# Kernel optimization log

Hardware: AMD Instinct MI355X
Metric: run time of the kernel (lower is better)

## Reference

```python
"""Hybrid bidirectional encoder trunk (Hymba-style parallel head groups), DEPTH layers.

Per layer (post-norm, DeepNorm residual scaling alpha=(2*DEPTH)^(1/4), adaLN conditioning):
  x <- LN_a(alpha*x + 0.5*(1+g1)*SwiGLU_1(x*(1+s1)+b1))
  x <- LN_b(alpha*x + (1+g2)*W_out[RMS(attn_group) | RMS(hyena_group)])
       (both groups read h = x*(1+s2)+b2 through one combined input projection)
  x <- LN_c(alpha*x + 0.5*(1+g3)*SwiGLU_2(x*(1+s3)+b3))
attn group: windowed GQA (|i-j|<=128) in banded 128-blocks, learned per-head sink logit,
            partial rotary (first quarter of head dims, theta=5e5).
hyena group: order-2 Hyena, centred width-3 short conv, two-sided implicit long filter
            (forward + backward lags, each from an FFN over sinusoidal features x decay window),
            applied with rfft/irfft padded to 2L.
Inputs: x_prompt (BATCH,SEQ,D), x_sample (DEC_BATCH,DEC_SEQ,D), c_prompt (BATCH,D), c_sample (DEC_BATCH,D).
Outputs: (y_prompt (BATCH,SEQ,D), y_sample (DEC_BATCH,DEC_SEQ,D)).
"""
import math
import jax, jax.numpy as jnp
from jax import lax

D_MODEL = 1024
BATCH = 16
SEQ = 4096
DEPTH = 4
DEC_BATCH = 16
DEC_SEQ = 2048

D_MIX = D_MODEL
D_ATTN = D_MIX // 2
D_HY = D_MIX - D_ATTN
HEAD_DIM = 64
N_Q_HEADS = D_ATTN // HEAD_DIM
N_KV_HEADS = 2
GQA_GROUP = N_Q_HEADS // N_KV_HEADS
KV_WIDTH = N_KV_HEADS * HEAD_DIM
ROT_DIM = HEAD_DIM // 4
ROPE_THETA = 500000.0
WINDOW = 128
BLOCK = 128
HY_ORDER = 2
SHORT_K = 3
FILTER_EMB = 33
FILTER_HID = 64
DECAY_TARGET = 1e-2
FAST_DECAY_PCT = 0.3
SLOW_DECAY_PCT = 1.5
D_FF = 2816
N_IN = D_ATTN + 2 * KV_WIDTH + (HY_ORDER + 1) * D_HY
N_MOD = 9
ALPHA = float((2 * DEPTH) ** 0.25)
BETA = float((8 * DEPTH) ** -0.25)
LN_EPS = 1e-5
RMS_EPS = 1e-6


def _layer_norm(x, g, b):
    xf = x.astype(jnp.float32)
    mu = xf.mean(-1, keepdims=True)
    var = jnp.square(xf - mu).mean(-1, keepdims=True)
    return ((xf - mu) * lax.rsqrt(var + LN_EPS) * g.astype(jnp.float32) + b.astype(jnp.float32)).astype(x.dtype)


def _rms_norm(x, g):
    xf = x.astype(jnp.float32)
    ms = jnp.square(xf).mean(-1, keepdims=True)
    return (xf * lax.rsqrt(ms + RMS_EPS) * g.astype(jnp.float32)).astype(x.dtype)


def _swiglu(h, wi, wo):
    g, u = jnp.split(h @ wi, 2, axis=-1)
    return (jax.nn.silu(g) * u) @ wo


def _partial_rope(x, L):
    inv = ROPE_THETA ** (-jnp.arange(0, ROT_DIM, 2, dtype=jnp.float32) / ROT_DIM)
    ang = jnp.arange(L, dtype=jnp.float32)[:, None] * inv[None]
    cos = jnp.cos(ang)[None, :, None, :]
    sin = jnp.sin(ang)[None, :, None, :]
    xr = x[..., :ROT_DIM].astype(jnp.float32)
    x1, x2 = xr[..., : ROT_DIM // 2], xr[..., ROT_DIM // 2:]
    rot = jnp.concatenate([x1 * cos - x2 * sin, x2 * cos + x1 * sin], axis=-1)
    return jnp.concatenate([rot.astype(x.dtype), x[..., ROT_DIM:]], axis=-1)


def _window_attention(q, k, v, sink):
    B, L = q.shape[0], q.shape[1]
    nb = L // BLOCK
    pad = ((0, 0), (BLOCK, BLOCK), (0, 0), (0, 0))

    def bands(t):
        tb = jnp.pad(t, pad).reshape(B, nb + 2, BLOCK, N_KV_HEADS, HEAD_DIM)
        return jnp.concatenate([tb[:, :-2], tb[:, 1:-1], tb[:, 2:]], axis=2)

    kb, vb = bands(k), bands(v)
    qb = q.reshape(B, nb, BLOCK, N_KV_HEADS, GQA_GROUP, HEAD_DIM)
    s = jnp.einsum('bnqkgd,bnskd->bnkgqs', qb, kb, preferred_element_type=jnp.float32) * (HEAD_DIM ** -0.5)
    qpos = jnp.arange(nb)[:, None] * BLOCK + jnp.arange(BLOCK)[None]
    kpos = (jnp.arange(nb)[:, None] - 1) * BLOCK + jnp.arange(3 * BLOCK)[None]
    valid = ((jnp.abs(qpos[:, :, None] - kpos[:, None, :]) <= WINDOW)
             & (kpos[:, None, :] >= 0) & (kpos[:, None, :] < L))
    s = jnp.where(valid[None, :, None, None], s, -jnp.inf)
    sink_f = sink.astype(jnp.float32).reshape(N_KV_HEADS, GQA_GROUP)[None, None, :, :, None, None]
    m = jnp.maximum(s.max(-1, keepdims=True), sink_f)
    p = jnp.exp(s - m)
    p = p / (p.sum(-1, keepdims=True) + jnp.exp(sink_f - m))
    o = jnp.einsum('bnkgqs,bnskd->bnqkgd', p.astype(v.dtype), vb)
    return o.reshape(B, L, N_Q_HEADS * HEAD_DIM)


def _short_conv(u, w, b):
    up = jnp.pad(u, ((0, 0), (1, 1), (0, 0)))
    return up[:, :-2] * w[0] + up[:, 1:-1] * w[1] + up[:, 2:] * w[2] + b


def _hyena_filters(L, w1, b1, w2, b2, w3, b3, w4, freq, decay):
    f32 = jnp.float32
    t = jnp.linspace(0.0, 1.0, L, dtype=f32)[:, None]
    n_bands = (FILTER_EMB - 1) // 2
    w = 2.0 * math.pi * jnp.arange(L, dtype=f32)[:, None] / L
    fb = jnp.linspace(1e-4, n_bands - 1, n_bands, dtype=f32)[None]
    z = jnp.concatenate([t, jnp.cos(fb * w), -jnp.sin(fb * w)], axis=-1)
    fr = freq.astype(f32)
    h = jnp.sin(fr * (z @ w1.astype(f32) + b1.astype(f32)))
    h = jnp.sin(fr * (h @ w2.astype(f32) + b2.astype(f32)))
    h = jnp.sin(fr * (h @ w3.astype(f32) + b3.astype(f32)))
    h = (h @ w4.astype(f32)).reshape(L, 2, D_HY)
    window = jnp.exp(-t[:, :, None] * jnp.abs(decay.astype(f32))[None])
    return h * window


def _bidir_long_conv(u, filt, bias):
    L = u.shape[1]
    hf, hb = filt[:, 0], filt[:, 1]
    kern = jnp.concatenate([hf[:1] + hb[:1], hf[1:], jnp.zeros((1, D_HY), jnp.float32), hb[:0:-1]], axis=0)
    uf = u.astype(jnp.float32)
    U = jnp.fft.rfft(uf, n=2 * L, axis=1)
    K = jnp.fft.rfft(kern, n=2 * L, axis=0)
    y = jnp.fft.irfft(U * K[None], n=2 * L, axis=1)[:, :L]
    return (y + uf * bias.astype(jnp.float32)).astype(u.dtype)


def _modulate(x, shift, scale):
    return x * (1.0 + scale[:, None, :]) + shift[:, None, :]


def _trunk(x, c, ada_w, ada_b, ffn1_wi, ffn1_wo, ffn2_wi, ffn2_wo, ln_g, ln_b, w_in, w_out, sink,
           grp_norm_g, hy_conv_w, hy_conv_b, hy_w1, hy_b1, hy_w2, hy_b2, hy_w3, hy_b3, hy_w4,
           hy_freq, hy_decay, hy_bias):
    B, L = x.shape[0], x.shape[1]
    for l in range(DEPTH):
        mod = (jax.nn.silu(c) @ ada_w[l] + ada_b[l]).reshape(B, N_MOD, D_MODEL)
        h = _modulate(x, mod[:, 0], mod[:, 1])
        f = _swiglu(h, ffn1_wi[l], ffn1_wo[l])
        x = _layer_norm(ALPHA * x + 0.5 * (1.0 + mod[:, 2][:, None, :]) * f, ln_g[l, 0], ln_b[l, 0])
        h = _modulate(x, mod[:, 3], mod[:, 4])
        z = h @ w_in[l]
        q, k, v, hz = jnp.split(z, [D_ATTN, D_ATTN + KV_WIDTH, D_ATTN + 2 * KV_WIDTH], axis=-1)
        q = _partial_rope(q.reshape(B, L, N_Q_HEADS, HEAD_DIM), L)
        k = _partial_rope(k.reshape(B, L, N_KV_HEADS, HEAD_DIM), L)
        v = v.reshape(B, L, N_KV_HEADS, HEAD_DIM)
        o_attn = _window_attention(q, k, v, sink[l])
        hz = _short_conv(hz, hy_conv_w[l], hy_conv_b[l])
        x0, x1, hv = jnp.split(hz, 3, axis=-1)
        filt = _hyena_filters(L, hy_w1[l], hy_b1[l], hy_w2[l], hy_b2[l], hy_w3[l], hy_b3[l], hy_w4[l],
                              hy_freq[l], hy_decay[l])
        o_hy = _bidir_long_conv(hv * x1, filt, hy_bias[l]) * x0
        o = jnp.concatenate([_rms_norm(o_attn, grp_norm_g[l, :D_ATTN]),
                             _rms_norm(o_hy, grp_norm_g[l, D_ATTN:])], axis=-1) @ w_out[l]
        x = _layer_norm(ALPHA * x + (1.0 + mod[:, 5][:, None, :]) * o, ln_g[l, 1], ln_b[l, 1])
        h = _modulate(x, mod[:, 6], mod[:, 7])
        f = _swiglu(h, ffn2_wi[l], ffn2_wo[l])
        x = _layer_norm(ALPHA * x + 0.5 * (1.0 + mod[:, 8][:, None, :]) * f, ln_g[l, 2], ln_b[l, 2])
    return x


def setup_inputs(seed: int = 0) -> dict:
    key = jax.random.key(seed)
    ks = jax.random.split(key, 32)
    f32 = jnp.float32
    n = lambda i, shape, s: jax.random.normal(ks[i], shape, f32) * s
    base_decay = jnp.abs(jnp.linspace(math.log(DECAY_TARGET) / FAST_DECAY_PCT,
                                      math.log(DECAY_TARGET) / SLOW_DECAY_PCT, D_HY, dtype=f32))
    return {
        "x_prompt": n(0, (BATCH, SEQ, D_MODEL), 1.0),
        "x_sample": n(1, (DEC_BATCH, DEC_SEQ, D_MODEL), 1.0),
        "c_prompt": n(2, (BATCH, D_MODEL), 1.0),
        "c_sample": n(3, (DEC_BATCH, D_MODEL), 1.0),
        "ada_w": n(4, (DEPTH, D_MODEL, N_MOD * D_MODEL), 0.5 * D_MODEL ** -0.5),
        "ada_b": n(5, (DEPTH, N_MOD * D_MODEL), 0.01),
        "ffn1_wi": n(6, (DEPTH, D_MODEL, 2 * D_FF), D_MODEL ** -0.5),
        "ffn1_wo": n(7, (DEPTH, D_FF, D_MODEL), BETA * D_FF ** -0.5),
        "ffn2_wi": n(8, (DEPTH, D_MODEL, 2 * D_FF), D_MODEL ** -0.5),
        "ffn2_wo": n(9, (DEPTH, D_FF, D_MODEL), BETA * D_FF ** -0.5),
        "ln_g": 1.0 + n(10, (DEPTH, 3, D_MODEL), 0.02),
        "ln_b": n(11, (DEPTH, 3, D_MODEL), 0.02),
        "w_in": n(12, (DEPTH, D_MODEL, N_IN), D_MODEL ** -0.5),
        "w_out": n(13, (DEPTH, D_MIX, D_MODEL), BETA * D_MIX ** -0.5),
        "sink": n(14, (DEPTH, N_Q_HEADS), 1.0),
        "grp_norm_g": 1.0 + n(15, (DEPTH, D_MIX), 0.02),
        "hy_conv_w": n(16, (DEPTH, SHORT_K, (HY_ORDER + 1) * D_HY), SHORT_K ** -0.5),
        "hy_conv_b": n(17, (DEPTH, (HY_ORDER + 1) * D_HY), 0.02),
        "hy_w1": n(18, (DEPTH, FILTER_EMB, FILTER_HID), FILTER_EMB ** -0.5),
        "hy_b1": n(19, (DEPTH, FILTER_HID), 0.02),
        "hy_w2": n(20, (DEPTH, FILTER_HID, FILTER_HID), FILTER_HID ** -0.5),
        "hy_b2": n(21, (DEPTH, FILTER_HID), 0.02),
        "hy_w3": n(22, (DEPTH, FILTER_HID, FILTER_HID), FILTER_HID ** -0.5),
        "hy_b3": n(23, (DEPTH, FILTER_HID), 0.02),
        "hy_w4": n(24, (DEPTH, FILTER_HID, 2 * D_HY), FILTER_HID ** -0.5),
        "hy_freq": 1.0 + n(25, (DEPTH, FILTER_HID), 0.05),
        "hy_decay": base_decay[None, None, :] * (1.0 + n(26, (DEPTH, 2, D_HY), 0.05)),
        "hy_bias": n(27, (DEPTH, D_HY), 0.5),
    }


def reference(x_prompt, x_sample, c_prompt, c_sample, ada_w, ada_b, ffn1_wi, ffn1_wo, ffn2_wi, ffn2_wo,
              ln_g, ln_b, w_in, w_out, sink, grp_norm_g, hy_conv_w, hy_conv_b, hy_w1, hy_b1, hy_w2, hy_b2,
              hy_w3, hy_b3, hy_w4, hy_freq, hy_decay, hy_bias):
    y_prompt = _trunk(x_prompt, c_prompt, ada_w, ada_b, ffn1_wi, ffn1_wo, ffn2_wi, ffn2_wo, ln_g, ln_b,
                      w_in, w_out, sink, grp_norm_g, hy_conv_w, hy_conv_b, hy_w1, hy_b1, hy_w2, hy_b2,
                      hy_w3, hy_b3, hy_w4, hy_freq, hy_decay, hy_bias)
    y_sample = _trunk(x_sample, c_sample, ada_w, ada_b, ffn1_wi, ffn1_wo, ffn2_wi, ffn2_wo, ln_g, ln_b,
                      w_in, w_out, sink, grp_norm_g, hy_conv_w, hy_conv_b, hy_w1, hy_b1, hy_w2, hy_b2,
                      hy_w3, hy_b3, hy_w4, hy_freq, hy_decay, hy_bias)
    return (y_prompt, y_sample)
```

## Files before the change

kernel.hip:

```cpp
#include <hip/hip_runtime.h>
#include <hip/hip_cooperative_groups.h>
#include <cstdio>
#include <cstdint>
namespace cg = cooperative_groups;
__device__ __forceinline__ int ltid() { int t = threadIdx.x; asm volatile("" : "+v"(t)); return t; }
template <class T> __device__ __forceinline__ T* lptr(T* q) { int z = 0; asm volatile("" : "+s"(z)); return q + z; }
namespace pg8 {
#define PG8_LAS __attribute__((address_space(3)))
typedef unsigned short bf16_t;
typedef short bf16x8 __attribute__((ext_vector_type(8)));
typedef float f32x4 __attribute__((ext_vector_type(4)));
typedef unsigned u32x4 __attribute__((ext_vector_type(4)));
constexpr int BM = 256, BK = 64, HALF = 128, HTB = HALF * BK * 2  , STAGE_BYTES = 8 * HTB, NXCD = 8, WGM = 8;

__host__ __device__ __forceinline__ int lds_byte(int r, int c) { const int st = (r >> 4) * 2 + (c >> 5), rr = r & 15, cc = c & 31, ob = rr * 64 + cc * 2; return st * 1024 + (ob ^ (((ob >> 9) & 1) << 5)); }
__host__ __device__ __forceinline__ void stage_rc(int b, int& R, int& C) { const int st = b / 1024, sb = b % 1024, swz = sb ^ (((sb >> 9) & 1) << 5); R = (st >> 1) * 16 + swz / 64; C = (st & 1) * 32 + (swz % 64) / 2; }
__host__ __device__ __forceinline__ int perm32(int rho) { const int n = rho >> 4, i = rho & 15; return 8 * (i >> 2) + 4 * n + (i & 3); }

struct Unit { int pm, pn; };
struct Gemm { const bf16_t* A; const bf16_t* Bt; int M, N, K; };
struct StaticOrder {
    int nM, nN, nwg, G, c;
    __host__ __device__ void init(int M, int N, int G_, int c_) { nM = M / BM; nN = N / BM; nwg = nM * nN; G = G_; c = c_; }
    __host__ __device__ bool next(int i, Unit& u) const {
        const long L = (long)i * G + c; if (L >= nwg) return false;
        int wgid = (int)L; { const int q = nwg / NXCD, r = nwg % NXCD, xcd = wgid % NXCD, off = wgid / NXCD; wgid = (xcd < r ? xcd * (q + 1) : r * (q + 1) + (xcd - r) * q) + off; }
        const int nig = WGM * nN, gid = wgid / nig, fm = gid * WGM, gsz = (nM - fm) < WGM ? (nM - fm) : WGM;
        u.pm = fm + ((wgid % nig) % gsz); u.pn = (wgid % nig) / gsz; return true;
    }
    __device__ __forceinline__ void a_ready(const Unit&) const {}
    __device__ __forceinline__ void done(const Unit&) const {}
};
__device__ __forceinline__ unsigned cvt_pk_bf16(float lo, float hi) { unsigned r; asm volatile("v_cvt_pk_bf16_f32 %0, %1, %2" : "=v"(r) : "v"(lo), "v"(hi)); return r; }
struct EpiSwiGLU {
    static constexpr bool PERM = true, AFTER_DRAIN = false;
    bf16_t* O;
    __device__ __forceinline__ void operator()(const f32x4 (&acc)[2][2][4][2], const Unit& u, int wr, int wc, int fr, int fq) const {
        const int row0 = u.pm * BM + wr * 64 + fr, col0 = u.pn * 128 + wc * 32 + 8 * fq;
#pragma unroll
        for (int ai = 0; ai < 2; ++ai)
#pragma unroll
            for (int m = 0; m < 4; ++m) {
                bf16_t* p = O + (size_t)(row0 + ai * HALF + m * 16) * 2816 + col0;
                float v[8];
#pragma unroll
                for (int n = 0; n < 2; ++n)
#pragma unroll
                    for (int j = 0; j < 4; ++j) { const float g = acc[ai][0][m][n][j], uu = acc[ai][1][m][n][j]; v[n * 4 + j] = g * uu * __builtin_amdgcn_rcpf(1.0f + __expf(-g)); }
                u32x4 pk; pk[0] = cvt_pk_bf16(v[0], v[1]); pk[1] = cvt_pk_bf16(v[2], v[3]); pk[2] = cvt_pk_bf16(v[4], v[5]); pk[3] = cvt_pk_bf16(v[6], v[7]);
                *(u32x4*)p = pk;
            }
    }
};
struct EpiResid {
    static constexpr bool PERM = false, AFTER_DRAIN = false;
    float* X; const float* gate; float coef; const float2* stats; const float* lng; const float* lnb;
    __device__ __forceinline__ void operator()(const f32x4 (&acc)[2][2][4][2], const Unit& u, int wr, int wc, int fr, int fq) const {
        const int bidx = u.pm < 256 ? (u.pm >> 4) : 16 + ((u.pm - 256) >> 3);
        const int row0 = u.pm * BM + wr * 64 + fr, col0 = u.pn * BM + wc * 32 + 4 * fq;
        const float* gp = gate + (size_t)bidx * 9216 + col0;
        float mu[2][4], rs[2][4];
#pragma unroll
        for (int ai = 0; ai < 2; ++ai)
#pragma unroll
            for (int m = 0; m < 4; ++m) {
                mu[ai][m] = 0.f; rs[ai][m] = 1.f;
                if (lng) { const float2 st = stats[row0 + ai * HALF + m * 16]; mu[ai][m] = st.x; rs[ai][m] = st.y; }
            }
#pragma unroll
        for (int bj = 0; bj < 2; ++bj)
#pragma unroll
            for (int n = 0; n < 2; ++n) {
                const int co = bj * HALF + n * 16;
                const f32x4 gt = (*(const f32x4*)(gp + co) + 1.0f) * coef;
                f32x4 gg = {1.f, 1.f, 1.f, 1.f}, be = {0.f, 0.f, 0.f, 0.f};
                if (lng) { gg = *(const f32x4*)(lng + col0 + co); be = *(const f32x4*)(lnb + col0 + co); }
#pragma unroll
                for (int ai = 0; ai < 2; ++ai)
#pragma unroll
                    for (int m = 0; m < 4; ++m) {
                        float* ptr = X + (size_t)(row0 + ai * HALF + m * 16) * 1024 + col0 + co;
                        const f32x4 xv = *(const f32x4*)ptr;
                        const f32x4 xl = (xv - mu[ai][m]) * rs[ai][m] * gg + be;
                        *(f32x4*)ptr = xl * 1.681792830507429f + gt * acc[ai][bj][m][n];
                    }
            }
    }
};
struct EpiStore {
    static constexpr bool PERM = true, AFTER_DRAIN = false;
    bf16_t* O; size_t ldc;
    __device__ __forceinline__ void operator()(const f32x4 (&acc)[2][2][4][2], const Unit& u, int wr, int wc, int fr, int fq) const {
        const int row0 = u.pm * BM + wr * 64 + fr, col0 = u.pn * BM + wc * 32 + 8 * fq;
#pragma unroll
        for (int ai = 0; ai < 2; ++ai)
#pragma unroll
            for (int m = 0; m < 4; ++m) { bf16_t* p = O + (size_t)(row0 + ai * HALF + m * 16) * ldc + col0;
#pragma unroll
                for (int bj = 0; bj < 2; ++bj) { const f32x4 v0 = acc[ai][bj][m][0], v1 = acc[ai][bj][m][1];
                    u32x4 pk; pk[0] = cvt_pk_bf16(v0[0], v0[1]); pk[1] = cvt_pk_bf16(v0[2], v0[3]); pk[2] = cvt_pk_bf16(v1[0], v1[1]); pk[3] = cvt_pk_bf16(v1[2], v1[3]);
                    *(u32x4*)(p + bj * HALF) = pk; } }
    }
};

struct EpiAny {
    static constexpr bool AFTER_DRAIN = false;
    int mode; bool perm; bf16_t* O; size_t ldc; float* X; const float* gate; float coef; const float2* stats; const float* lng; const float* lnb;
    __device__ __forceinline__ void operator()(const f32x4 (&acc)[2][2][4][2], const Unit& u, int wr, int wc, int fr, int fq) const {
        if (mode == 0) { EpiSwiGLU e{O}; e(acc, u, wr, wc, fr, fq); }
        else if (mode == 1) { EpiResid e{X, gate, coef, stats, lng, lnb}; e(acc, u, wr, wc, fr, fq); }
        else { EpiStore e{O, ldc}; e(acc, u, wr, wc, fr, fq); }
    }
};
template <class Epi, class Sched, bool ALIGN_EPI = false, bool SP2 = false>
__device__ __forceinline__ void gemm_phase(PG8_LAS unsigned char* lds, const Gemm g, const Sched& S, const Epi& E) {
    const int tid = ltid(), wid = __builtin_amdgcn_readfirstlane(tid >> 6), lane = tid & 63, wr = wid >> 2, wc = wid & 3, fr = lane & 15, fq = lane >> 4;
    const int K = g.K, nt = K / BK;
    unsigned voffA[2], voffB[2];
#pragma unroll
    for (int i = 0; i < 2; ++i) { int R, C; stage_rc(tid * 16 + i * 8192, R, C); const int Rb = E.perm ? ((R & ~31) + perm32(R & 31)) : R;
        voffA[i] = (unsigned)(R * K + C) * 2u; voffB[i] = (unsigned)(Rb * K + C) * 2u; }
    const size_t kstep = (size_t)(BK * 2);
    const size_t hstep = (size_t)HALF * K * 2;
    const size_t tstep = 2 * hstep;
    const unsigned ldsw = (unsigned)wid * 1024u;
    const int aoff = lds_byte(wr * 64 + fr, fq * 8), boff = lds_byte(wc * 32 + fr, fq * 8);
#define PG8_SA(b, h) (((b) * 2 + (h)) * HTB)
#define PG8_SB(b, h) ((4 + (b) * 2 + (h)) * HTB)
#define PG8_STAGE(bufoff, gbase, voff) do { _Pragma("unroll") for (int _i = 0; _i < 2; ++_i) \
        __builtin_amdgcn_global_load_lds((const unsigned*)((const char*)(gbase) + (voff)[_i]), (PG8_LAS unsigned*)(lds + (bufoff) + ldsw + _i * 8192), 16, 0, 0); } while (0)
#define PG8_LDA(dst, b, h) do { _Pragma("unroll") for (int m = 0; m < 4; ++m) _Pragma("unroll") for (int k = 0; k < 2; ++k) dst[m][k] = *(const PG8_LAS bf16x8*)(lds + PG8_SA(b, h) + aoff + m * 2048 + k * 1024); } while (0)
#define PG8_LDB(dst, b, h) do { _Pragma("unroll") for (int n = 0; n < 2; ++n) _Pragma("unroll") for (int k = 0; k < 2; ++k) dst[n][k] = *(const PG8_LAS bf16x8*)(lds + PG8_SB(b, h) + boff + n * 2048 + k * 1024); } while (0)
#define PG8_MMA(ai, bj, At, Bt) do { __builtin_amdgcn_s_setprio(1); _Pragma("unroll") for (int m = 0; m < 4; ++m) _Pragma("unroll") for (int n = 0; n < 2; ++n) _Pragma("unroll") for (int k = 0; k < 2; ++k) \
        acc[ai][bj][m][n] = __builtin_amdgcn_mfma_f32_16x16x32_bf16(Bt[n][k], At[m][k], acc[ai][bj][m][n], 0, 0, 0); __builtin_amdgcn_s_setprio(0); } while (0)
#define PG8_WAIT_V(n) asm volatile("s_waitcnt vmcnt(" #n ")" ::: "memory")
#define PG8_WAIT_L(n) asm volatile("s_waitcnt lgkmcnt(" #n ")" ::: "memory")
#define PG8_BAR __builtin_amdgcn_s_barrier()
#define PG8_SCHED __builtin_amdgcn_sched_barrier(0)
    Unit cur, nxt; int ui = 0;
    if (!S.next(0, cur)) return;
    f32x4 acc[2][2][4][2];
#pragma unroll
    for (int a = 0; a < 2; ++a)
#pragma unroll
        for (int b = 0; b < 2; ++b)
#pragma unroll
            for (int m = 0; m < 4; ++m)
#pragma unroll
                for (int n = 0; n < 2; ++n) acc[a][b][m][n] = (f32x4){0.f, 0.f, 0.f, 0.f};
    bf16x8 At[4][2], B0[2][2], B1[2][2];
    const char* cA = (const char*)g.A + (size_t)cur.pm * tstep; const char* cB = (const char*)g.Bt + (size_t)cur.pn * tstep;
    S.a_ready(cur);
    if constexpr (SP2) {
        PG8_STAGE(PG8_SB(0, 0), cB, voffB); PG8_STAGE(PG8_SB(0, 1), cB + hstep, voffB); PG8_STAGE(PG8_SA(0, 0), cA, voffA); PG8_STAGE(PG8_SA(0, 1), cA + hstep, voffA);
        if (wr == 1) PG8_BAR;
        PG8_WAIT_V(2); PG8_BAR;
        PG8_STAGE(PG8_SB(1, 0), cB + kstep, voffB); PG8_STAGE(PG8_SA(1, 0), cA + kstep, voffA); PG8_STAGE(PG8_SB(1, 1), cB + hstep + kstep, voffB);
        PG8_WAIT_V(6); PG8_BAR;
    } else {
        PG8_STAGE(PG8_SB(0, 0), cB, voffB); PG8_STAGE(PG8_SA(0, 0), cA, voffA); PG8_STAGE(PG8_SB(0, 1), cB + hstep, voffB); PG8_STAGE(PG8_SA(0, 1), cA + hstep, voffA);
        if (wr == 1) PG8_BAR;
        PG8_WAIT_V(4); PG8_BAR;
        PG8_STAGE(PG8_SB(1, 0), cB + kstep, voffB); PG8_STAGE(PG8_SA(1, 0), cA + kstep, voffA); PG8_STAGE(PG8_SB(1, 1), cB + hstep + kstep, voffB);
        PG8_WAIT_V(6); PG8_BAR;
    }
    for (;;) {
        const bool has_next = S.next(ui + 1, nxt);
        const char* nA = has_next ? (const char*)g.A + (size_t)nxt.pm * tstep : cA; const char* nB = has_next ? (const char*)g.Bt + (size_t)nxt.pn * tstep : cB;
// ... 396 lines not shown
    }
    {
        const float* MOD = (const float*)(wsp + OFF_MOD);
        bf16_t* H = (bf16_t*)(wsp + OFF_H);
        for (int row = blockIdx.x * 8 + w; row < MTOT; row += gridDim.x * 8) {
            const float* src = row < 65536 ? PIN[0] + (size_t)row * 1024 : PIN[1] + (size_t)(row - 65536) * 1024;
            const float* md = MOD + (size_t)row_bidx(row) * 9216;
#pragma unroll
            for (int i = 0; i < 4; ++i) {
                const int col = i * 256 + lane * 4;
                const f32x4 v = *(const f32x4*)(src + col), sh = *(const f32x4*)(md + col), scl = *(const f32x4*)(md + 1024 + col);
                *(f32x4*)(xp + (size_t)row * 1024 + col) = v;
                const f32x4 h = v * (scl + 1.0f) + sh;
                u32x2 pk; pk[0] = pk2(h[0], h[1]); pk[1] = pk2(h[2], h[3]);
                *(u32x2*)(H + (size_t)row * 1024 + col) = pk;
            }
        }
    }
}

__device__ __forceinline__ void lnmod_phase(unsigned char* wsp, float* xp, const float* __restrict__ g, const float* __restrict__ bb, const float* __restrict__ modbase, bool write_x) {
    const int tid = ltid(), lane = tid & 63, w = tid >> 6;
    bf16_t* H = (bf16_t*)(wsp + OFF_H);
    float2* stats = (float2*)(wsp + OFF_STATS);
    constexpr int NR = 4;
    for (int rp = blockIdx.x * 8 + w; rp < MTOT / NR; rp += gridDim.x * 8) {
        const int row = rp * NR;
        float* xr = xp + (size_t)row * 1024;
        f32x4 v[NR][4];
#pragma unroll
        for (int r2 = 0; r2 < NR; ++r2)
#pragma unroll
            for (int i = 0; i < 4; ++i) v[r2][i] = *(const f32x4*)(xr + r2 * 1024 + i * 256 + lane * 4);
        float mean[NR], rstd[NR];
#pragma unroll
        for (int r2 = 0; r2 < NR; ++r2) {
            float s = 0.f;
#pragma unroll
            for (int i = 0; i < 4; ++i) s += v[r2][i][0] + v[r2][i][1] + v[r2][i][2] + v[r2][i][3];
            mean[r2] = s;
        }
#pragma unroll
        for (int o = 1; o < 64; o <<= 1)
#pragma unroll
            for (int r2 = 0; r2 < NR; ++r2) mean[r2] += __shfl_xor(mean[r2], o);
#pragma unroll
        for (int r2 = 0; r2 < NR; ++r2) {
            mean[r2] *= (1.0f / 1024.0f);
            float q = 0.f;
#pragma unroll
            for (int i = 0; i < 4; ++i) { const f32x4 d = v[r2][i] - mean[r2]; q += d[0] * d[0] + d[1] * d[1] + d[2] * d[2] + d[3] * d[3]; }
            rstd[r2] = q;
        }
#pragma unroll
        for (int o = 1; o < 64; o <<= 1)
#pragma unroll
            for (int r2 = 0; r2 < NR; ++r2) rstd[r2] += __shfl_xor(rstd[r2], o);
#pragma unroll
        for (int r2 = 0; r2 < NR; ++r2) {
            rstd[r2] = rsqrtf(rstd[r2] * (1.0f / 1024.0f) + 1e-5f);
            if (lane == 0) stats[row + r2] = make_float2(mean[r2], rstd[r2]);
        }
        const float* md = modbase ? modbase + (size_t)row_bidx(row) * 9216 : nullptr;
#pragma unroll
        for (int i = 0; i < 4; ++i) {
            const int col = i * 256 + lane * 4;
            const f32x4 gg = *(const f32x4*)(g + col), be = *(const f32x4*)(bb + col);
            f32x4 sh = {0.f, 0.f, 0.f, 0.f}, scl = {0.f, 0.f, 0.f, 0.f};
            if (md) { sh = *(const f32x4*)(md + col); scl = *(const f32x4*)(md + 1024 + col); }
#pragma unroll
            for (int r2 = 0; r2 < NR; ++r2) {
                const f32x4 xn = (v[r2][i] - mean[r2]) * rstd[r2] * gg + be;
                if (write_x) *(f32x4*)(xr + r2 * 1024 + col) = xn;
                if (md) {
                    const f32x4 h = xn * (scl + 1.0f) + sh;
                    u32x2 pk; pk[0] = pk2(h[0], h[1]); pk[1] = pk2(h[2], h[3]);
                    *(u32x2*)(H + (size_t)(row + r2) * 1024 + col) = pk;
                }
            }
        }
    }
}

__device__ __forceinline__ u32x4 rope_apply(u32x4 mine, u32x4 other, const float2* __restrict__ tab, int second) {
    u32x4 out;
#pragma unroll
    for (int q = 0; q < 4; ++q) {
        const f32x4 cs = *(const f32x4*)(tab + 2 * q);
        const float m0 = bf_lo(mine[q]), m1 = bf_hi(mine[q]), o0 = bf_lo(other[q]), o1 = bf_hi(other[q]);
        const float r0 = second ? m0 * cs[0] + o0 * cs[1] : m0 * cs[0] - o0 * cs[1];
        const float r1 = second ? m1 * cs[2] + o1 * cs[3] : m1 * cs[2] - o1 * cs[3];
        out[q] = pk2(r0, r1);
    }
    return out;
}

__device__ __forceinline__ void attn_unit(const Params& p, int l, int ua, unsigned char* smem) {
    const int zl = launder0(); unsigned char* const wsp = lptr(p.ws); float* const xp = lptr(p.X); (void)xp;
    const int tid = ltid(), lane = tid & 63, w = tid >> 6;
    const int qb = ua >> 1, g = ua & 1;
    int blk, nb;
    if (qb < 512) { blk = qb & 31; nb = 32; } else { blk = (qb - 512) & 15; nb = 16; }
    const int row0 = qb * 128, pos0 = blk * 128;
    const bool hasPrev = blk > 0, hasNext = blk < nb - 1;
    const bf16_t* ZA = (const bf16_t*)(wsp + OFF_ZA);
    const bf16_t* ZT = (const bf16_t*)(wsp + OFF_ZT);
    bf16_t* A2 = (bf16_t*)(wsp + OFF_H);
    const float2* rope = (const float2*)(wsp + OFF_ROPE);
    unsigned char* Ks = smem;
    unsigned char* Vs = smem + 55296;
#pragma unroll
    for (int i = 0; i < 6; ++i) {
        const int idx = tid + 512 * i, kb = idx >> 3, part = idx & 7, b3 = kb >> 7;
        const bool valid = (b3 == 1) || (b3 == 0 && hasPrev) || (b3 == 2 && hasNext);
        u32x4 v = {0u, 0u, 0u, 0u};
        if (valid) {
            const bf16_t* src = ZA + (size_t)(row0 - 128 + kb) * 768 + 512 + g * 64;
            v = *(const u32x4*)(src + part * 8);
            if (part < 2) { const u32x4 o = *(const u32x4*)(src + (part ^ 1) * 8); v = rope_apply(v, o, rope + (size_t)(pos0 - 128 + kb) * 8, part); }
        }
        *(u32x4*)(Ks + kb * 144 + part * 16) = v;
    }
#pragma unroll
    for (int i = 0; i < 6; ++i) {
        const int idx = tid + 512 * i, d = idx / 48, part = idx % 48, kb0 = part * 8, b3 = kb0 >> 7;
        const bool valid = (b3 == 1) || (b3 == 0 && hasPrev) || (b3 == 2 && hasNext);
        u32x4 v = {0u, 0u, 0u, 0u};
        if (valid) v = *(const u32x4*)(ZT + (size_t)(1536 + g * 64 + d) * MTOT + row0 - 128 + kb0);
        *(u32x4*)(Vs + d * 784 + part * 16) = v;
    }
    __syncthreads();
    const int hh = w >> 1, head = g * 4 + hh;
    const float sinkv = PIN[14][l * 8 + head];
    const int r = lane & 31, h = lane >> 5;
    for (int qt = 0; qt < 2; ++qt) {
        const int qi = (w & 1) * 2 + qt;
        const int qrow = row0 + 32 * qi + r, qpos = pos0 + 32 * qi + r;
        const bf16_t* qsrc = ZA + (size_t)qrow * 768 + head * 64;
        bf16x8 qf[4];
#pragma unroll
        for (int s = 0; s < 4; ++s) {
            u32x4 v = *(const u32x4*)(qsrc + 16 * s + 8 * h);
            if (s == 0) { const u32x4 o = *(const u32x4*)(qsrc + 8 * (1 - h)); v = rope_apply(v, o, rope + (size_t)qpos * 8, h); }
#pragma unroll
            for (int q = 0; q < 4; ++q) v[q] = pk2(bf_lo(v[q]) * 0.125f, bf_hi(v[q]) * 0.125f);
            qf[s] = __builtin_bit_cast(bf16x8, v);
        }
        float mrun = sinkv, lsum = 1.0f;
        f32x16 O[2];
#pragma unroll
        for (int dt = 0; dt < 2; ++dt)
#pragma unroll
            for (int e = 0; e < 16; ++e) O[dt][e] = 0.f;
#pragma nounroll
        for (int ch = 0; ch < 3; ++ch) {
            f32x16 S[3];
#pragma unroll
            for (int c = 0; c < 3; ++c) {
#pragma unroll
                for (int e = 0; e < 16; ++e) S[c][e] = 0.f;
                const unsigned char* kp = Ks + (32 * (qi + 3 * ch + c) + r) * 144 + h * 16;
#pragma unroll
                for (int s = 0; s < 4; ++s) { const bf16x8 kf = *(const bf16x8*)(kp + s * 32); S[c] = __builtin_amdgcn_mfma_f32_32x32x16_bf16(kf, qf[s], S[c], 0, 0, 0); }
            }
            float cmax = -1e30f;
#pragma unroll
            for (int c = 0; c < 3; ++c) {
                const int tp = 3 * ch + c, b3 = (qi + tp) >> 2;
                const bool tv = (b3 == 1) || (b3 == 0 && hasPrev) || (b3 == 2 && hasNext);
#pragma unroll
                for (int e = 0; e < 16; ++e) {
                    const int kk = (e & 3) + 8 * (e >> 2) + 4 * h;
                    bool ok = tv;
                    if (c == 0) ok = ok && (tp != 0 || kk >= r);
                    if (c == 2) ok = ok && (tp != 8 || kk <= r);
                    const float sv = ok ? S[c][e] : -1e30f;
                    S[c][e] = sv; cmax = fmaxf(cmax, sv);
                }
            }
            cmax = fmaxf(cmax, __shfl_xor(cmax, 32));
            const float mnew = fmaxf(mrun, cmax), scl = __expf(mrun - mnew);
            mrun = mnew;
            float psum = 0.f;
#pragma unroll
            for (int c = 0; c < 3; ++c)
#pragma unroll
                for (int e = 0; e < 16; ++e) { const float pv = __expf(S[c][e] - mnew); S[c][e] = pv; psum += pv; }
            psum += __shfl_xor(psum, 32);
            lsum = lsum * scl + psum;
#pragma unroll
            for (int dt = 0; dt < 2; ++dt)
#pragma unroll
                for (int e = 0; e < 16; ++e) O[dt][e] *= scl;
#pragma unroll
            for (int c = 0; c < 3; ++c)
#pragma unroll
                for (int s2 = 0; s2 < 2; ++s2) {
                    u32x4 pp; pp[0] = pk2(S[c][8 * s2 + 0], S[c][8 * s2 + 1]); pp[1] = pk2(S[c][8 * s2 + 2], S[c][8 * s2 + 3]); pp[2] = pk2(S[c][8 * s2 + 4], S[c][8 * s2 + 5]); pp[3] = pk2(S[c][8 * s2 + 6], S[c][8 * s2 + 7]);
                    const bf16x8 pf = __builtin_bit_cast(bf16x8, pp);
#pragma unroll
                    for (int dt = 0; dt < 2; ++dt) {
                        const unsigned char* vp = Vs + (32 * dt + r) * 784 + (32 * (qi + 3 * ch + c) + 16 * s2 + 4 * h) * 2;
                        const u32x2 lo = *(const u32x2*)vp, hi = *(const u32x2*)(vp + 16);
                        u32x4 vv; vv[0] = lo[0]; vv[1] = lo[1]; vv[2] = hi[0]; vv[3] = hi[1];
                        O[dt] = __builtin_amdgcn_mfma_f32_32x32x16_bf16(__builtin_bit_cast(bf16x8, vv), pf, O[dt], 0, 0, 0);
                    }
                }
        }
        const float inv = 1.0f / lsum;
        bf16_t* op = A2 + (size_t)qrow * 1024 + head * 64;
#pragma unroll
        for (int dt = 0; dt < 2; ++dt)
#pragma unroll
            for (int gq = 0; gq < 4; ++gq) {
                u32x2 o; o[0] = pk2(O[dt][4 * gq + 0] * inv, O[dt][4 * gq + 1] * inv); o[1] = pk2(O[dt][4 * gq + 2] * inv, O[dt][4 * gq + 3] * inv);
                *(u32x2*)(op + 32 * dt + 8 * gq + 4 * h) = o;
            }
    }
    __syncthreads();
}

template <int LOGN>
__device__ __forceinline__ void hyena_unit(const Params& p, int l, int hu, unsigned char* smem, bool dry = false) {
    const int zl = launder0(); unsigned char* const wsp = lptr(p.ws);
    const int tid = ltid();
    constexpr int L = 1 << (LOGN - 1), logN = LOGN, N = 2 * L;
    const int bidx = (LOGN == 13 ? 0 : 16) + (hu >> 7), cq = hu & 127;
    const size_t rb = bidx < 16 ? (size_t)bidx * 4096 : 65536 + (size_t)(bidx - 16) * 2048;
    float2* buf = (float2*)smem;
    bf16_t* ZT = (bf16_t*)(wsp + OFF_ZT);
    const float* cw = PIN[16] + (size_t)l * 3 * 1536; const float* cb = PIN[17] + (size_t)l * 1536;
    const int t8 = tid * 8; const bool act = t8 < L;
    float u[2][2][8], x0c[2][2][8];
    if (act) {
#pragma unroll
        for (int pp = 0; pp < 2; ++pp) {
            const int c1 = 4 * cq + 2 * pp;
#pragma unroll
            for (int cc = 0; cc < 2; ++cc) {
                float cv[3][8];
#pragma unroll
                for (int gi = 0; gi < 3; ++gi) {
                    const int col = gi * 512 + c1 + cc;
                    const bf16_t* src = ZT + (size_t)col * MTOT + rb + t8;
                    const u32x4 raw = *(const u32x4*)src;
                    float in[10];
                    in[0] = t8 > 0 ? bf2f(src[-1]) : 0.f;
                    in[9] = (t8 + 8 < L) ? bf2f(src[8]) : 0.f;
#pragma unroll
                    for (int q = 0; q < 4; ++q) { in[1 + 2 * q] = bf_lo(raw[q]); in[2 + 2 * q] = bf_hi(raw[q]); }
                    const float w0 = cw[col], w1 = cw[1536 + col], w2 = cw[3072 + col], bsv = cb[col];
#pragma unroll
                    for (int j = 0; j < 8; ++j) cv[gi][j] = w0 * in[j] + w1 * in[j + 1] + w2 * in[j + 2] + bsv;
                }
#pragma unroll
                for (int j = 0; j < 8; ++j) { u[pp][cc][j] = cv[2][j] * cv[1][j]; x0c[pp][cc][j] = cv[0][j]; }
            }
            float2* bb = buf + pp * FFT_BUF_STRIDE;
#pragma unroll
            for (int j = 0; j < 8; ++j) { bb[PIX(t8 + j)] = make_float2(u[pp][0][j], u[pp][1][j]); bb[PIX(L + t8 + j)] = make_float2(0.f, 0.f); }
        }
    }
    __syncthreads();
    fft_fwd<LOGN, 2>(buf, tid);
    {
        const float2* KF = (const float2*)(wsp + OFF_KF);
#pragma unroll
        for (int pp = 0; pp < 2; ++pp) {
            const int c1 = 4 * cq + 2 * pp;
            const float2* K1 = KF + (size_t)l * KF_LAYER + (bidx < 16 ? (size_t)c1 * KS4 : (size_t)512 * KS4 + (size_t)c1 * KS2);
            const float2* K2 = K1 + (bidx < 16 ? KS4 : KS2);
            float2* bb = buf + pp * FFT_BUF_STRIDE;
#pragma unroll
            for (int i = 0; i < 9; ++i) {
                const int k = tid + 512 * i; if (k > L) continue;
                const int pa = (int)(__brev((unsigned)k) >> (32 - logN)), pb = (int)(__brev((unsigned)((N - k) & (N - 1))) >> (32 - logN));
                const float2 a = bb[PIX(pa)], b = bb[PIX(pb)];
                const float u1x = a.x + b.x, u1y = a.y - b.y, u2x = a.y + b.y, u2y = b.x - a.x;
                const float2 k1 = K1[k], k2 = K2[k];
                const float p1x = u1x * k1.x - u1y * k1.y, p1y = u1x * k1.y + u1y * k1.x;
                const float p2x = u2x * k2.x - u2y * k2.y, p2y = u2x * k2.y + u2y * k2.x;
                bb[PIX(pa)] = make_float2(p1x - p2y, p1y + p2x);
                if (pb != pa) bb[PIX(pb)] = make_float2(p1x + p2y, p2x - p1y);
            }
        }
    }
    __syncthreads();
    fft_inv<LOGN, 2>(buf, tid);
    if (act) {
#pragma unroll
        for (int pp = 0; pp < 2; ++pp) {
            const int c1 = 4 * cq + 2 * pp;
            const float2* bb = buf + pp * FFT_BUF_STRIDE;
#pragma unroll
            for (int cc = 0; cc < 2; ++cc) {
                const float bias = PIN[27][l * 512 + c1 + cc];
                float o[8];
#pragma unroll
                for (int j = 0; j < 8; ++j) { const float2 y = bb[PIX(t8 + j)]; o[j] = ((cc ? y.y : y.x) + u[pp][cc][j] * bias) * x0c[pp][cc][j]; }
                u32x4 pk; pk[0] = pk2(o[0], o[1]); pk[1] = pk2(o[2], o[3]); pk[2] = pk2(o[4], o[5]); pk[3] = pk2(o[6], o[7]);
                if (!dry) *(u32x4*)(ZT + (size_t)(c1 + cc) * MTOT + rb + t8) = pk;
            }
        }
    }
    __syncthreads();
}

__device__ __forceinline__ void rms_unit(const Params& p, int l, int rc, unsigned char* smem) {
    const int zl = launder0(); unsigned char* const wsp = lptr(p.ws); float* const xp = lptr(p.X); (void)xp;
    const int tid = ltid(), lane = tid & 63, w = tid >> 6;
    const int row0 = rc * 64;
    bf16_t* A2 = (bf16_t*)(wsp + OFF_H);
    const bf16_t* ZT = (const bf16_t*)(wsp + OFF_ZT);
    const float* gn = PIN[15] + (size_t)l * 1024;
    {
        const f32x4 g0 = *(const f32x4*)(gn + lane * 8), g1 = *(const f32x4*)(gn + lane * 8 + 4);
        bf16_t* ap = A2 + (size_t)(row0 + w * 8) * 1024 + lane * 8;
        u32x4 va[8]; float ss[8];
#pragma unroll
        for (int rr = 0; rr < 8; ++rr) va[rr] = *(const u32x4*)(ap + (size_t)rr * 1024);
#pragma unroll
        for (int rr = 0; rr < 8; ++rr) {
            float a = 0.f;
#pragma unroll
            for (int q = 0; q < 4; ++q) { const float lo = bf_lo(va[rr][q]), hi = bf_hi(va[rr][q]); a += lo * lo + hi * hi; }
            ss[rr] = a;
        }
#pragma unroll
        for (int o = 1; o < 64; o <<= 1)
#pragma unroll
            for (int rr = 0; rr < 8; ++rr) ss[rr] += __shfl_xor(ss[rr], o);
#pragma unroll
        for (int rr = 0; rr < 8; ++rr) {
// ... 209 lines not shown
```

Before: 20.90 ms.

## Batch global loads ahead of use in residual epilogue, attention staging, and hyena conv

Several stages now issue all their global loads up front into registers before doing any math or LDS writes, so more memory requests are in flight at once. This covers the residual/LN epilogue (X and stats), the attention K/V tile staging, the Q rope load, and the hyena short-conv input. The K rope work is moved so one thread per key row loads both halves and the rope table and writes the rotated first 32 columns. The volatile qualifier is also dropped from the bf16 pack asm so the compiler can schedule it freely. The cost is higher register pressure, which may reduce occupancy.

After: 20.28 ms. 1.03x faster.

```diff
diff --git a/kernel.hip b/kernel.hip
--- a/kernel.hip
+++ b/kernel.hip
@@ -31,7 +31,7 @@
     __device__ __forceinline__ void a_ready(const Unit&) const {}
     __device__ __forceinline__ void done(const Unit&) const {}
 };
-__device__ __forceinline__ unsigned cvt_pk_bf16(float lo, float hi) { unsigned r; asm volatile("v_cvt_pk_bf16_f32 %0, %1, %2" : "=v"(r) : "v"(lo), "v"(hi)); return r; }
+__device__ __forceinline__ unsigned cvt_pk_bf16(float lo, float hi) { unsigned r; asm("v_cvt_pk_bf16_f32 %0, %1, %2" : "=v"(r) : "v"(lo), "v"(hi)); return r; }
 struct EpiSwiGLU {
     static constexpr bool PERM = true, AFTER_DRAIN = false;
     bf16_t* O;
@@ -59,14 +59,6 @@
         const int bidx = u.pm < 256 ? (u.pm >> 4) : 16 + ((u.pm - 256) >> 3);
         const int row0 = u.pm * BM + wr * 64 + fr, col0 = u.pn * BM + wc * 32 + 4 * fq;
         const float* gp = gate + (size_t)bidx * 9216 + col0;
-        float mu[2][4], rs[2][4];
-#pragma unroll
-        for (int ai = 0; ai < 2; ++ai)
-#pragma unroll
-            for (int m = 0; m < 4; ++m) {
-                mu[ai][m] = 0.f; rs[ai][m] = 1.f;
-                if (lng) { const float2 st = stats[row0 + ai * HALF + m * 16]; mu[ai][m] = st.x; rs[ai][m] = st.y; }
-            }
 #pragma unroll
         for (int bj = 0; bj < 2; ++bj)
 #pragma unroll
@@ -76,14 +68,20 @@
                 f32x4 gg = {1.f, 1.f, 1.f, 1.f}, be = {0.f, 0.f, 0.f, 0.f};
                 if (lng) { gg = *(const f32x4*)(lng + col0 + co); be = *(const f32x4*)(lnb + col0 + co); }
 #pragma unroll
-                for (int ai = 0; ai < 2; ++ai)
+                for (int ai = 0; ai < 2; ++ai) {
+                    f32x4 xv[4]; float2 st[4];
+                    int zv = 0; asm volatile("" : "+v"(zv));
+                    float* xb = X + (size_t)(row0 + ai * HALF) * 1024 + col0 + co + zv;
+                    const float2* sb = stats + row0 + ai * HALF + zv;
+#pragma unroll
+                    for (int m = 0; m < 4; ++m) { xv[m] = *(const f32x4*)(xb + m * 16384); st[m] = sb[m * 16]; }
 #pragma unroll
                     for (int m = 0; m < 4; ++m) {
-                        float* ptr = X + (size_t)(row0 + ai * HALF + m * 16) * 1024 + col0 + co;
-                        const f32x4 xv = *(const f32x4*)ptr;
-                        const f32x4 xl = (xv - mu[ai][m]) * rs[ai][m] * gg + be;
-                        *(f32x4*)ptr = xl * 1.681792830507429f + gt * acc[ai][bj][m][n];
+                        const float mu = lng ? st[m].x : 0.f, rs = lng ? st[m].y : 1.f;
+                        const f32x4 xl = (xv[m] - mu) * rs * gg + be;
+                        *(f32x4*)(xb + m * 16384) = xl * 1.681792830507429f + gt * acc[ai][bj][m][n];
                     }
+                }
             }
     }
 };
@@ -646,14 +644,13 @@
     }
 }
 
-__device__ __forceinline__ u32x4 rope_apply(u32x4 mine, u32x4 other, const float2* __restrict__ tab, int second) {
+__device__ __forceinline__ u32x4 rope_apply(u32x4 mine, u32x4 other, const f32x4 (&cs)[4], int second) {
     u32x4 out;
 #pragma unroll
     for (int q = 0; q < 4; ++q) {
-        const f32x4 cs = *(const f32x4*)(tab + 2 * q);
         const float m0 = bf_lo(mine[q]), m1 = bf_hi(mine[q]), o0 = bf_lo(other[q]), o1 = bf_hi(other[q]);
-        const float r0 = second ? m0 * cs[0] + o0 * cs[1] : m0 * cs[0] - o0 * cs[1];
-        const float r1 = second ? m1 * cs[2] + o1 * cs[3] : m1 * cs[2] - o1 * cs[3];
+        const float r0 = second ? m0 * cs[q][0] + o0 * cs[q][1] : m0 * cs[q][0] - o0 * cs[q][1];
+        const float r1 = second ? m1 * cs[q][2] + o1 * cs[q][3] : m1 * cs[q][2] - o1 * cs[q][3];
         out[q] = pk2(r0, r1);
     }
     return out;
@@ -673,25 +670,42 @@
     const float2* rope = (const float2*)(wsp + OFF_ROPE);
     unsigned char* Ks = smem;
     unsigned char* Vs = smem + 55296;
-#pragma unroll
-    for (int i = 0; i < 6; ++i) {
-        const int idx = tid + 512 * i, kb = idx >> 3, part = idx & 7, b3 = kb >> 7;
-        const bool valid = (b3 == 1) || (b3 == 0 && hasPrev) || (b3 == 2 && hasNext);
-        u32x4 v = {0u, 0u, 0u, 0u};
-        if (valid) {
-            const bf16_t* src = ZA + (size_t)(row0 - 128 + kb) * 768 + 512 + g * 64;
-            v = *(const u32x4*)(src + part * 8);
-            if (part < 2) { const u32x4 o = *(const u32x4*)(src + (part ^ 1) * 8); v = rope_apply(v, o, rope + (size_t)(pos0 - 128 + kb) * 8, part); }
-        }
-        *(u32x4*)(Ks + kb * 144 + part * 16) = v;
-    }
-#pragma unroll
-    for (int i = 0; i < 6; ++i) {
-        const int idx = tid + 512 * i, d = idx / 48, part = idx % 48, kb0 = part * 8, b3 = kb0 >> 7;
-        const bool valid = (b3 == 1) || (b3 == 0 && hasPrev) || (b3 == 2 && hasNext);
-        u32x4 v = {0u, 0u, 0u, 0u};
-        if (valid) v = *(const u32x4*)(ZT + (size_t)(1536 + g * 64 + d) * MTOT + row0 - 128 + kb0);
-        *(u32x4*)(Vs + d * 784 + part * 16) = v;
+    {
+        u32x4 kv[5], vv[6], k0 = {0u, 0u, 0u, 0u}, k1 = {0u, 0u, 0u, 0u};
+        f32x4 cs[4];
+#pragma unroll
+        for (int q = 0; q < 4; ++q) cs[q] = (f32x4){1.f, 0.f, 1.f, 0.f};
+#pragma unroll
+        for (int i = 0; i < 5; ++i) {
+            const int idx = tid + 512 * i, kb = idx / 6, part = 2 + idx % 6, b3 = kb >> 7;
+            const bool valid = (idx < 2304) && ((b3 == 1) || (b3 == 0 && hasPrev) || (b3 == 2 && hasNext));
+            kv[i] = (u32x4){0u, 0u, 0u, 0u};
+            if (valid) kv[i] = *(const u32x4*)(ZA + (size_t)(row0 - 128 + kb) * 768 + 512 + g * 64 + part * 8);
+        }
+#pragma unroll
+        for (int i = 0; i < 6; ++i) {
+            const int idx = tid + 512 * i, d = idx / 48, part = idx % 48, kb0 = part * 8, b3 = kb0 >> 7;
+            const bool valid = (b3 == 1) || (b3 == 0 && hasPrev) || (b3 == 2 && hasNext);
+            vv[i] = (u32x4){0u, 0u, 0u, 0u};
+            if (valid) vv[i] = *(const u32x4*)(ZT + (size_t)(1536 + g * 64 + d) * MTOT + row0 - 128 + kb0);
+        }
+        const int rkb = tid, rb3 = rkb >> 7;
+        const bool rvalid = (rkb < 384) && ((rb3 == 1) || (rb3 == 0 && hasPrev) || (rb3 == 2 && hasNext));
+        if (rvalid) {
+            const bf16_t* src = ZA + (size_t)(row0 - 128 + rkb) * 768 + 512 + g * 64;
+            k0 = *(const u32x4*)src; k1 = *(const u32x4*)(src + 8);
+            const f32x4* tp = (const f32x4*)(rope + (size_t)(pos0 - 128 + rkb) * 8);
+#pragma unroll
+            for (int q = 0; q < 4; ++q) cs[q] = tp[q];
+        }
+#pragma unroll
+        for (int i = 0; i < 5; ++i) { const int idx = tid + 512 * i, kb = idx / 6, part = 2 + idx % 6; if (idx < 2304) *(u32x4*)(Ks + kb * 144 + part * 16) = kv[i]; }
+#pragma unroll
+        for (int i = 0; i < 6; ++i) { const int idx = tid + 512 * i, d = idx / 48, part = idx % 48; *(u32x4*)(Vs + d * 784 + part * 16) = vv[i]; }
+        if (rkb < 384) {
+            const u32x4 r0 = rope_apply(k0, k1, cs, 0), r1 = rope_apply(k1, k0, cs, 1);
+            *(u32x4*)(Ks + rkb * 144) = r0; *(u32x4*)(Ks + rkb * 144 + 16) = r1;
+        }
     }
     __syncthreads();
     const int hh = w >> 1, head = g * 4 + hh;
@@ -702,13 +716,21 @@
         const int qrow = row0 + 32 * qi + r, qpos = pos0 + 32 * qi + r;
         const bf16_t* qsrc = ZA + (size_t)qrow * 768 + head * 64;
         bf16x8 qf[4];
-#pragma unroll
-        for (int s = 0; s < 4; ++s) {
-            u32x4 v = *(const u32x4*)(qsrc + 16 * s + 8 * h);
-            if (s == 0) { const u32x4 o = *(const u32x4*)(qsrc + 8 * (1 - h)); v = rope_apply(v, o, rope + (size_t)qpos * 8, h); }
-#pragma unroll
-            for (int q = 0; q < 4; ++q) v[q] = pk2(bf_lo(v[q]) * 0.125f, bf_hi(v[q]) * 0.125f);
-            qf[s] = __builtin_bit_cast(bf16x8, v);
+        {
+            u32x4 qv[4]; f32x4 cs[4];
+#pragma unroll
+            for (int s = 0; s < 4; ++s) qv[s] = *(const u32x4*)(qsrc + 16 * s + 8 * h);
+            const u32x4 qo = *(const u32x4*)(qsrc + 8 * (1 - h));
+            const f32x4* tp = (const f32x4*)(rope + (size_t)qpos * 8);
+#pragma unroll
+            for (int q = 0; q < 4; ++q) cs[q] = tp[q];
+            qv[0] = rope_apply(qv[0], qo, cs, h);
+#pragma unroll
+            for (int s = 0; s < 4; ++s) {
+#pragma unroll
+                for (int q = 0; q < 4; ++q) qv[s][q] = pk2(bf_lo(qv[s][q]) * 0.125f, bf_hi(qv[s][q]) * 0.125f);
+                qf[s] = __builtin_bit_cast(bf16x8, qv[s]);
+            }
         }
         float mrun = sinkv, lsum = 1.0f;
         f32x16 O[2];
@@ -797,6 +819,17 @@
     const int t8 = tid * 8; const bool act = t8 < L;
     float u[2][2][8], x0c[2][2][8];
     if (act) {
+        u32x4 raw[2][2][3]; bf16_t pvr[2][2][3], nxr[2][2][3];
+        const int po = t8 > 0 ? -1 : 0, no = (t8 + 8 < L) ? 8 : 7;
+#pragma unroll
+        for (int pp = 0; pp < 2; ++pp)
+#pragma unroll
+            for (int cc = 0; cc < 2; ++cc)
+#pragma unroll
+                for (int gi = 0; gi < 3; ++gi) {
+                    const bf16_t* src = ZT + (size_t)(gi * 512 + 4 * cq + 2 * pp + cc) * MTOT + rb + t8;
+                    raw[pp][cc][gi] = *(const u32x4*)src; pvr[pp][cc][gi] = src[po]; nxr[pp][cc][gi] = src[no];
+                }
 #pragma unroll
         for (int pp = 0; pp < 2; ++pp) {
             const int c1 = 4 * cq + 2 * pp;
@@ -806,13 +839,11 @@
 #pragma unroll
                 for (int gi = 0; gi < 3; ++gi) {
                     const int col = gi * 512 + c1 + cc;
-                    const bf16_t* src = ZT + (size_t)col * MTOT + rb + t8;
-                    const u32x4 raw = *(const u32x4*)src;
                     float in[10];
-                    in[0] = t8 > 0 ? bf2f(src[-1]) : 0.f;
-                    in[9] = (t8 + 8 < L) ? bf2f(src[8]) : 0.f;
-#pragma unroll
-                    for (int q = 0; q < 4; ++q) { in[1 + 2 * q] = bf_lo(raw[q]); in[2 + 2 * q] = bf_hi(raw[q]); }
+                    in[0] = t8 > 0 ? bf2f(pvr[pp][cc][gi]) : 0.f;
+                    in[9] = (t8 + 8 < L) ? bf2f(nxr[pp][cc][gi]) : 0.f;
+#pragma unroll
+                    for (int q = 0; q < 4; ++q) { in[1 + 2 * q] = bf_lo(raw[pp][cc][gi][q]); in[2 + 2 * q] = bf_hi(raw[pp][cc][gi][q]); }
                     const float w0 = cw[col], w1 = cw[1536 + col], w2 = cw[3072 + col], bsv = cb[col];
 #pragma unroll
                     for (int j = 0; j < 8; ++j) cv[gi][j] = w0 * in[j] + w1 * in[j + 1] + w2 * in[j + 2] + bsv;
```
